# Kernel optimization log

Hardware: AMD Instinct MI355X
Metric: run time of the kernel (lower is better)

## Reference

```python
"""Two layers of a chunk-causal hybrid streaming-encoder trunk with parallel gated token mixers.

Each layer is one pre-RMSNorm mixer sub-layer. A single combined input projection feeds four
parallel branches, and each branch carries its own SiLU gate path:
  A: chunked spatial-gating MLP (gMLP), 4 channel groups, 128x128 position-mixing matrices
  B: multi-scale trailing-window pooling (PoolFormer), windows 2/4/8/16, per-group linear map
  C: multi-head latent attention (DeepSeek-V3) with compressed KV, decoupled rotary key, QK-norm
  D: stick-breaking attention (no softmax, no positional encoding), strictly causal
Each branch is mapped to D_MODEL and weighted by a per-channel sigmoid gate taken from the same
combined projection. The gated branches are summed and passed through one output projection.
After the mixer, a gated per-layer input embedding is added to the residual stream.

Inputs:  x (BATCH, SEQ, D_MODEL) f32, p (DEPTH, BATCH, SEQ, 256) f32,
         positions (BATCH, SEQ) int32, plus per-layer parameters stacked on a leading DEPTH axis.
Output:  (BATCH, SEQ, D_MODEL).
"""
import jax, jax.numpy as jnp
from jax import lax
import numpy as np

D_MODEL = 1024
BATCH = 4
SEQ = 8192
DEPTH = 2

CHUNK = 64
Q_BLOCK = 128
PLE_DIM = 256
EPS = 1e-6
NEG_INF = -1e30

SGU_WIDTH = 512
SGU_GROUPS = 4
SGU_GROUP_DIM = SGU_WIDTH // SGU_GROUPS
SGU_BLOCK = 128
POOL_WINDOWS = (2, 4, 8, 16)
POOL_WIDTH = 512
POOL_GROUPS = len(POOL_WINDOWS)
POOL_GROUP_DIM = POOL_WIDTH // POOL_GROUPS
MLA_HEADS = 4
MLA_NOPE = 128
MLA_ROPE = 64
MLA_QK = MLA_NOPE + MLA_ROPE
MLA_V = 128
MLA_WIDTH = MLA_HEADS * MLA_V
MLA_Q_RANK = 256
MLA_KV_RANK = 128
ROPE_THETA = 10000.0
SB_HEADS = 4
SB_HEAD_DIM = 128
SB_WIDTH = SB_HEADS * SB_HEAD_DIM

N_BRANCH = 4
IN_SIZES = (SGU_WIDTH, SGU_WIDTH, SGU_WIDTH,
            POOL_WIDTH, POOL_WIDTH,
            MLA_Q_RANK, MLA_KV_RANK, MLA_ROPE, MLA_WIDTH,
            SB_WIDTH, SB_WIDTH, SB_WIDTH, SB_WIDTH,
            N_BRANCH * D_MODEL)
N_IN = sum(IN_SIZES)


def rms_norm(x, g):
    xf = x.astype(jnp.float32)
    y = xf * lax.rsqrt(jnp.mean(xf * xf, axis=-1, keepdims=True) + EPS)
    return (y * g.astype(jnp.float32)).astype(x.dtype)


def layer_norm(x, g, b):
    xf = x.astype(jnp.float32)
    mu = jnp.mean(xf, axis=-1, keepdims=True)
    xc = xf - mu
    y = xc * lax.rsqrt(jnp.mean(xc * xc, axis=-1, keepdims=True) + EPS)
    return (y * g.astype(jnp.float32) + b.astype(jnp.float32)).astype(x.dtype)


def apply_rope(x, positions):
    half = x.shape[-1] // 2
    freqs = ROPE_THETA ** (-jnp.arange(half, dtype=jnp.float32) / half)
    ang = positions.astype(jnp.float32)[:, :, None] * freqs
    cos = jnp.cos(ang)[:, :, None, :]
    sin = jnp.sin(ang)[:, :, None, :]
    xf = x.astype(jnp.float32)
    x1, x2 = xf[..., :half], xf[..., half:]
    return jnp.concatenate([x1 * cos - x2 * sin, x2 * cos + x1 * sin], axis=-1).astype(x.dtype)


def sweep_query_blocks(block_fn, q):
    b, s, h, d = q.shape
    nb = s // Q_BLOCK
    qb = q.reshape(b, nb, Q_BLOCK, h, d).transpose(1, 0, 2, 3, 4)
    out = lax.map(block_fn, (qb, jnp.arange(nb)))
    return out.transpose(1, 0, 2, 3, 4).reshape(b, s, h, out.shape[-1])


def spatial_gating(u, v, ln_g, ln_b, w_s, b_s):
    b, s, _ = v.shape
    v = layer_norm(v, ln_g, ln_b)
    nb = s // SGU_BLOCK
    vb = v.reshape(b, nb, SGU_BLOCK, SGU_GROUPS, SGU_GROUP_DIM)
    pos_chunk = jnp.arange(SGU_BLOCK) // CHUNK
    mask = pos_chunk[None, :] <= pos_chunk[:, None]
    w = jnp.where(mask[None], w_s, jnp.zeros_like(w_s))
    mixed = jnp.einsum('gts,bnsgc->bntgc', w, vb) + b_s.T[None, None, :, :, None]
    return u * mixed.reshape(b, s, SGU_WIDTH)


def multiscale_pool(xb, w_pool, scale):
    b, s, _ = xb.shape
    xf = xb.astype(jnp.float32).reshape(b, s, POOL_GROUPS, POOL_GROUP_DIM)
    cs = jnp.cumsum(xf, axis=1)
    t = jnp.arange(s)
    pooled = []
    for g, win in enumerate(POOL_WINDOWS):
        csg = cs[:, :, g]
        lagged = jnp.pad(csg, ((0, 0), (win, 0), (0, 0)))[:, :s]
        count = jnp.minimum(t + 1, win).astype(jnp.float32)[None, :, None]
        pooled.append((csg - lagged) / count - xf[:, :, g])
    pooled = jnp.stack(pooled, axis=2)
    y = jnp.einsum('bsgc,gcd->bsgd', pooled, w_pool.astype(jnp.float32)).reshape(b, s, POOL_WIDTH)
    return (y * scale.astype(jnp.float32)).astype(xb.dtype)


def latent_attention(c_q, c_kv, c_kr, positions, cq_g, w_uq, ckv_g, w_ukv, qn_g, kn_g):
    b, s, _ = c_q.shape
    q = (rms_norm(c_q, cq_g) @ w_uq).reshape(b, s, MLA_HEADS, MLA_QK)
    kv = (rms_norm(c_kv, ckv_g) @ w_ukv).reshape(b, s, MLA_HEADS, MLA_NOPE + MLA_V)
    k_nope, v = kv[..., :MLA_NOPE], kv[..., MLA_NOPE:]
    k_rope = jnp.broadcast_to(c_kr[:, :, None, :], (b, s, MLA_HEADS, MLA_ROPE))
    k = jnp.concatenate([k_nope, k_rope], axis=-1)
    q = rms_norm(q, qn_g)
    k = rms_norm(k, kn_g)
    q = jnp.concatenate([q[..., :MLA_NOPE], apply_rope(q[..., MLA_NOPE:], positions)], axis=-1)
    k = jnp.concatenate([k[..., :MLA_NOPE], apply_rope(k[..., MLA_NOPE:], positions)], axis=-1)
    qf, kf, vf = q.astype(jnp.float32), k.astype(jnp.float32), v.astype(jnp.float32)
    key_chunk = jnp.arange(s) // CHUNK
    scale = MLA_QK ** -0.5

    def block(args):
        qi, i = args
        sc = jnp.einsum('bqhd,bkhd->bhqk', qi, kf) * scale
        q_chunk = (i * Q_BLOCK + jnp.arange(Q_BLOCK)) // CHUNK
        mask = key_chunk[None, :] <= q_chunk[:, None]
        w = jax.nn.softmax(jnp.where(mask, sc, NEG_INF), axis=-1)
        return jnp.einsum('bhqk,bkhd->bqhd', w, vf)

    o = sweep_query_blocks(block, qf)
    return o.reshape(b, s, MLA_WIDTH).astype(c_q.dtype)


def stick_breaking_attention(q, k, v):
    b, s, _ = q.shape
    qf = q.astype(jnp.float32).reshape(b, s, SB_HEADS, SB_HEAD_DIM)
    kf = k.astype(jnp.float32).reshape(b, s, SB_HEADS, SB_HEAD_DIM)
    vf = v.astype(jnp.float32).reshape(b, s, SB_HEADS, SB_HEAD_DIM)
    key_pos = jnp.arange(s)
    scale = SB_HEAD_DIM ** -0.5

    def block(args):
        qi, i = args
        z = jnp.einsum('bqhd,bkhd->bhqk', qi, kf) * scale
        q_pos = i * Q_BLOCK + jnp.arange(Q_BLOCK)
        strict = key_pos[None, :] < q_pos[:, None]
        log_keep = jnp.where(strict, jax.nn.log_sigmoid(-z), 0.0)
        after = lax.cumsum(log_keep, axis=3, reverse=True) - log_keep
        a = jnp.where(strict, jnp.exp(jax.nn.log_sigmoid(z) + after), 0.0)
        return jnp.einsum('bhqk,bkhd->bqhd', a, vf)

    o = sweep_query_blocks(block, qf)
    return o.reshape(b, s, SB_WIDTH).astype(q.dtype)


def setup_inputs(seed: int = 0) -> dict:
    key = jax.random.key(seed)
    ks = jax.random.split(key, 32)
    f32 = jnp.float32

    def nrm(k, shape, scale):
        return jax.random.normal(k, shape, f32) * scale

    def gain(k, shape):
        return 1.0 + 0.05 * jax.random.normal(k, shape, f32)

    x = jax.random.normal(ks[0], (BATCH, SEQ, D_MODEL), f32)
    p = jax.random.normal(ks[1], (DEPTH, BATCH, SEQ, PLE_DIM), f32)
    offsets = jax.random.randint(ks[2], (BATCH, 1), 0, 4096, dtype=jnp.int32)
    positions = (jnp.arange(SEQ, dtype=jnp.int32)[None, :] + offsets).astype(jnp.int32)
    return {
        'x': x,
        'p': p,
        'positions': positions,
        'norm_g': gain(ks[3], (DEPTH, D_MODEL)),
        'w_in': nrm(ks[4], (DEPTH, D_MODEL, N_IN), D_MODEL ** -0.5),
        'ln_v_g': gain(ks[5], (DEPTH, SGU_WIDTH)),
        'ln_v_b': nrm(ks[6], (DEPTH, SGU_WIDTH), 0.02),
        'sgu_w': nrm(ks[7], (DEPTH, SGU_GROUPS, SGU_BLOCK, SGU_BLOCK), SGU_BLOCK ** -0.5),
        'sgu_b': 1.0 + 0.1 * jax.random.normal(ks[8], (DEPTH, SGU_GROUPS, SGU_BLOCK), f32),
        'w_a_out': nrm(ks[9], (DEPTH, SGU_WIDTH, D_MODEL), SGU_WIDTH ** -0.5),
        'pool_w': nrm(ks[10], (DEPTH, POOL_GROUPS, POOL_GROUP_DIM, POOL_GROUP_DIM), POOL_GROUP_DIM ** -0.5),
        'pool_scale': 1.0 + 0.1 * jax.random.normal(ks[11], (DEPTH, POOL_WIDTH), f32),
        'w_b_out': nrm(ks[12], (DEPTH, POOL_WIDTH, D_MODEL), POOL_WIDTH ** -0.5),
        'cq_norm_g': gain(ks[13], (DEPTH, MLA_Q_RANK)),
        'w_uq': nrm(ks[14], (DEPTH, MLA_Q_RANK, MLA_HEADS * MLA_QK), MLA_Q_RANK ** -0.5),
        'ckv_norm_g': gain(ks[15], (DEPTH, MLA_KV_RANK)),
        'w_ukv': nrm(ks[16], (DEPTH, MLA_KV_RANK, MLA_HEADS * (MLA_NOPE + MLA_V)), MLA_KV_RANK ** -0.5),
        'q_norm_g': gain(ks[17], (DEPTH, MLA_QK)),
        'k_norm_g': gain(ks[18], (DEPTH, MLA_QK)),
        'w_c_out': nrm(ks[19], (DEPTH, MLA_WIDTH, D_MODEL), MLA_WIDTH ** -0.5),
        'w_d_out': nrm(ks[20], (DEPTH, SB_WIDTH, D_MODEL), SB_WIDTH ** -0.5),
        'w_o': nrm(ks[21], (DEPTH, D_MODEL, D_MODEL), D_MODEL ** -0.5),
        'w_ple': nrm(ks[22], (DEPTH, PLE_DIM, D_MODEL), PLE_DIM ** -0.5),
        'ple_norm_g': gain(ks[23], (DEPTH, D_MODEL)),
        'w_ple_gate': nrm(ks[24], (DEPTH, D_MODEL, D_MODEL), D_MODEL ** -0.5),
    }


def reference(x, p, positions, norm_g, w_in, ln_v_g, ln_v_b, sgu_w, sgu_b, w_a_out,
              pool_w, pool_scale, w_b_out, cq_norm_g, w_uq, ckv_norm_g, w_ukv,
              q_norm_g, k_norm_g, w_c_out, w_d_out, w_o, w_ple, ple_norm_g, w_ple_gate):
    b, s, d = x.shape
    split_at = [int(o) for o in np.cumsum(IN_SIZES)[:-1]]
    for i in range(DEPTH):
        h = rms_norm(x, norm_g[i])
        proj = h @ w_in[i]
        (a_u, a_v, a_z, b_x, b_z, c_q, c_kv, c_kr, c_z,
         d_q, d_k, d_v, d_z, gates) = jnp.split(proj, split_at, axis=-1)

        y_a = (spatial_gating(a_u, a_v, ln_v_g[i], ln_v_b[i], sgu_w[i], sgu_b[i])
               * jax.nn.silu(a_z)) @ w_a_out[i]
        y_b = (multiscale_pool(b_x, pool_w[i], pool_scale[i]) * jax.nn.silu(b_z)) @ w_b_out[i]
        y_c = (latent_attention(c_q, c_kv, c_kr, positions, cq_norm_g[i], w_uq[i],
                                ckv_norm_g[i], w_ukv[i], q_norm_g[i], k_norm_g[i])
               * jax.nn.silu(c_z)) @ w_c_out[i]
        y_d = (stick_breaking_attention(d_q, d_k, d_v) * jax.nn.silu(d_z)) @ w_d_out[i]

        g = jax.nn.sigmoid(gates).reshape(b, s, N_BRANCH, d)
        branches = jnp.stack([y_a, y_b, y_c, y_d], axis=2)
        merged = jnp.sum(g * branches, axis=2)
        x = x + merged @ w_o[i]

        e = p[i] @ w_ple[i]
        x = x + jax.nn.sigmoid(rms_norm(x, ple_norm_g[i]) @ w_ple_gate[i]) * e
    return x
```

## Files before the change

kernel.hip:

```cpp
#include <hip/hip_runtime.h>
#include <hip/hip_cooperative_groups.h>
#include <cstdio>
namespace cg = cooperative_groups;

typedef unsigned short u16;
using bf16x8 = __attribute__((ext_vector_type(8))) short;
using f32x4 = __attribute__((ext_vector_type(4))) float;
using i32x4 = __attribute__((ext_vector_type(4))) int;
using u32x2 = __attribute__((ext_vector_type(2))) unsigned;
typedef __bf16 bf16x2_t __attribute__((ext_vector_type(2)));
typedef float f32x2_t __attribute__((ext_vector_type(2)));
#define DI __device__ __forceinline__
#define CBAR() asm volatile("" ::: "memory")
#define MFMA16(a, b, c) __builtin_amdgcn_mfma_f32_16x16x32_bf16((a), (b), (c), 0, 0, 0)

constexpr int T_TOK = 32768, SEQ = 8192, DM = 1024;
constexpr float EPS = 1e-6f;
constexpr size_t MiB = 1u << 20;
constexpr size_t OFF_W = 0, OFF_PB = 32 * MiB, OFF_HB = 48 * MiB, OFF_ACTA = 112 * MiB, OFF_ACTB = 144 * MiB,
                 OFF_ACTC = 176 * MiB, OFF_ACTD = 208 * MiB, OFF_PROJC = 240 * MiB, OFF_QRAW = 272 * MiB,
                 OFF_KC = 320 * MiB, OFF_VTC = 368 * MiB, OFF_PROJD = 400 * MiB, OFF_VTD = 464 * MiB,
                 OFF_ROPE = 496 * MiB, OFF_BAR = 504 * MiB, OFF_PROJA = 400 * MiB, OFF_PROJB = 464 * MiB, OFF_POOLED = 240 * MiB, OFF_MERGED = 272 * MiB;
constexpr size_t W_IN = 0, W_A = 9961472, W_B = W_A + 524288, W_C = W_B + 524288, W_D = W_C + 524288,
                 W_O = W_D + 524288, W_PLE = W_O + 1048576, W_G = W_PLE + 262144, W_UQ = W_G + 1048576,
// ... 737 lines not shown
  for (int kt = 0; kt < ntile; ++kt) {
    const int cur = kt & 1;
    if (kt + 1 < ntile) A_STAGE(cur ^ 1, kt + 1);
    if (kt <= my_last) {
      const char* Kb = shm + cur * BUF_B;
      const char* Vb = Kb + KT_B;
      f32x4 s[4][2];
#pragma unroll
      for (int i = 0; i < 4; ++i) { s[i][0] = f32x4{0.f, 0.f, 0.f, 0.f}; s[i][1] = f32x4{0.f, 0.f, 0.f, 0.f}; }
      const char* Kf = Kb + lds_byte<6>(fr, fq * 8);
      const char* Vf = Vb + lds_byte<2>(fr, fq * 8);
      bf16x8 kf[2][4], vf0[8], vf1[8];
#pragma unroll
      for (int sub = 0; sub < 4; ++sub) kf[0][sub] = *(const bf16x8*)(Kf + sub * 6144);
#pragma unroll
      for (int ks = 0; ks < 6; ++ks) {
        if (ks < 5) {
#pragma unroll
          for (int sub = 0; sub < 4; ++sub) kf[(ks + 1) & 1][sub] = *(const bf16x8*)(Kf + sub * 6144 + (ks + 1) * 1024);
        } else {
#pragma unroll
          for (int dvs = 0; dvs < 8; ++dvs) vf0[dvs] = *(const bf16x8*)(Vf + dvs * 2048);
        }
#pragma unroll
        for (int sub = 0; sub < 4; ++sub) {
          s[sub][0] = MFMA16(kf[ks & 1][sub], qf[0][ks], s[sub][0]);
          s[sub][1] = MFMA16(kf[ks & 1][sub], qf[1][ks], s[sub][1]);
        }
      }
      __builtin_amdgcn_sched_group_barrier(0x100, 4, 0);
#pragma unroll
      for (int i = 0; i < 20; ++i) { __builtin_amdgcn_sched_group_barrier(0x100, 1, 0); __builtin_amdgcn_sched_group_barrier(0x008, 2, 0); }
#pragma unroll
      for (int i = 0; i < 4; ++i) { __builtin_amdgcn_sched_group_barrier(0x100, 2, 0); __builtin_amdgcn_sched_group_barrier(0x008, 2, 0); }
      __builtin_amdgcn_sched_barrier(0);
      bf16x8 pf[2][2];
#pragma unroll
      for (int qs = 0; qs < 2; ++qs) {
#pragma unroll
        for (int kk = 0; kk < 2; ++kk) {
          float pv[8];
#pragma unroll
          for (int j = 0; j < 4; ++j) {
            pv[j] = __builtin_amdgcn_exp2f(s[2 * kk][qs][j] - B2);
            pv[4 + j] = __builtin_amdgcn_exp2f(s[2 * kk + 1][qs][j] - B2);
          }
          lsum[qs] += ((pv[0] + pv[1]) + (pv[2] + pv[3])) + ((pv[4] + pv[5]) + (pv[6] + pv[7]));
          i32x4 pk;
#pragma unroll
          for (int e = 0; e < 4; ++e) pk[e] = (int)pack2(pv[2 * e], pv[2 * e + 1]);
          pf[kk][qs] = __builtin_bit_cast(bf16x8, pk);
        }
      }
      __builtin_amdgcn_sched_barrier(0);
#pragma unroll
      for (int dvs = 0; dvs < 8; ++dvs) vf1[dvs] = *(const bf16x8*)(Vf + dvs * 2048 + 1024);
#pragma unroll
      for (int dvs = 0; dvs < 8; ++dvs) {
        o[dvs][0] = MFMA16(vf0[dvs], pf[0][0], o[dvs][0]);
        o[dvs][1] = MFMA16(vf0[dvs], pf[0][1], o[dvs][1]);
      }
#pragma unroll
      for (int dvs = 0; dvs < 8; ++dvs) {
        o[dvs][0] = MFMA16(vf1[dvs], pf[1][0], o[dvs][0]);
        o[dvs][1] = MFMA16(vf1[dvs], pf[1][1], o[dvs][1]);
      }
#pragma unroll
      for (int i = 0; i < 8; ++i) { __builtin_amdgcn_sched_group_barrier(0x100, 1, 0); __builtin_amdgcn_sched_group_barrier(0x008, 2, 0); }
      __builtin_amdgcn_sched_group_barrier(0x008, 16, 0);
      __builtin_amdgcn_sched_barrier(0);
    }
    asm volatile("s_waitcnt vmcnt(0)" ::: "memory");
    __syncthreads();
  }
#undef A_STAGE
  u16* actC = (u16*)(P.ws + OFF_ACTC);
#pragma unroll
  for (int qs = 0; qs < 2; ++qs) {
    float lt = lsum[qs];
    lt += __shfl_xor(lt, 16);
    lt += __shfl_xor(lt, 32);
    const float inv = 1.f / lt;
    u16* dp = actC + (size_t)(b * SEQ + q0 + qs * 16 + fr) * 512 + h * 128 + fq * 4;
#pragma unroll
    for (int dvs = 0; dvs < 8; ++dvs) {
      u32x2 gz = *(const u32x2*)(dp + dvs * 16);
      u32x2 ov = {pack2(o[dvs][qs][0] * inv * bflo(gz[0]), o[dvs][qs][1] * inv * bfhi(gz[0])),
                  pack2(o[dvs][qs][2] * inv * bflo(gz[1]), o[dvs][qs][3] * inv * bfhi(gz[1]))};
      if (!dry) *(u32x2*)(dp + dvs * 16) = ov;
    }
  }
}

DI void phase_attn_c(const Params& P, int l, char* shm, int dry) {
  const int lane = tid_() & 63;
  float gq = 0.f, gk = 0.f;
#pragma unroll
  for (int i = 0; i < 3; ++i) {
    gq = fmaxf(gq, fabsf(P.q_norm_g[l * 192 + lane + i * 64]));
    gk = fmaxf(gk, fabsf(P.k_norm_g[l * 192 + lane + i * 64]));
  }
#pragma unroll
  for (int o = 32; o > 0; o >>= 1) { gq = fmaxf(gq, __shfl_xor(gq, o)); gk = fmaxf(gk, __shfl_xor(gk, o)); }
  const float B2 = 13.856406460551018f * 1.4426950408889634f * gq * gk;
  for (int it = blockIdx.x; it < 256; it += gridDim.x) {
    const int bh = it >> 4, pr = it & 15, b = bh >> 2, h = bh & 3;
#pragma clang loop unroll(disable)
    for (int hf = 0; hf < 2; ++hf) attn_c_item(P, l, b, h, hf ? pr : 31 - pr, shm, B2, dry);
  }
}

DI void phase_sgu(const Params& P, int l, char* shm, int dry = 0) {
  const int tid = tid_(), wid = tid >> 6, lane = tid & 63, fr = lane & 15, fq = lane >> 4;
  u16* vT = (u16*)shm;
  float* st = (float*)(shm + 128 * 136 * 2);
  const u16* projA = (const u16*)(P.ws + OFF_PROJA);
  u16* actA = (u16*)(P.ws + OFF_ACTA);
  const u16* Wsgu = (const u16*)(P.ws + OFF_W) + W_SGU;
  const float* lng = P.ln_v_g + l * 512;
  const float* lnb = P.ln_v_b + l * 512;
  const float* sb = P.sgu_b + l * 512;
  for (int nb = blockIdx.x; nb < 256; nb += gridDim.x) {
    const int T0 = nb * 128;
    {
      const int tok = tid >> 2, qu = tid & 3;
      const u16* p = projA + (size_t)(T0 + tok) * 1024 + 512 + qu * 128;
      float s1 = 0.f, s2 = 0.f;
#pragma unroll
      for (int i = 0; i < 16; ++i) {
        i32x4 v = *(const i32x4*)(p + i * 8);
#pragma unroll
        for (int e = 0; e < 4; ++e) {
          float a = bflo((unsigned)v[e]), c = bfhi((unsigned)v[e]);
          s1 += a + c;
          s2 += a * a + c * c;
        }
      }
      s1 += __shfl_xor(s1, 1); s2 += __shfl_xor(s2, 1);
      s1 += __shfl_xor(s1, 2); s2 += __shfl_xor(s2, 2);
      const float mean = s1 * (1.f / 512.f);
      const float var = fmaxf(s2 * (1.f / 512.f) - mean * mean, 0.f);
      if (qu == 0) { st[tok] = mean; st[128 + tok] = rsqrtf(var + EPS); }
    }
    __syncthreads();
    for (int g = 0; g < 4; ++g) {
      {
        const int s = tid >> 2, cq = tid & 3;
        const float mean = st[s], rstd = st[128 + s];
        const u16* p = projA + (size_t)(T0 + s) * 1024 + 512 + g * 128 + cq * 32;
#pragma unroll
        for (int i = 0; i < 4; ++i) {
          i32x4 v = *(const i32x4*)(p + i * 8);
#pragma unroll
          for (int e = 0; e < 4; ++e) {
            const int c = cq * 32 + i * 8 + 2 * e;
            float a = (bflo((unsigned)v[e]) - mean) * rstd * lng[g * 128 + c] + lnb[g * 128 + c];
            float d = (bfhi((unsigned)v[e]) - mean) * rstd * lng[g * 128 + c + 1] + lnb[g * 128 + c + 1];
            vT[c * 136 + s] = f2bf(a);
            vT[(c + 1) * 136 + s] = f2bf(d);
          }
        }
      }
      __syncthreads();
      f32x4 acc[8];
#pragma unroll
      for (int i = 0; i < 8; ++i) acc[i] = f32x4{0.f, 0.f, 0.f, 0.f};
      const u16* wp = Wsgu + (size_t)(g * 128 + wid * 16 + fr) * 128 + fq * 8;
#pragma unroll
      for (int ks = 0; ks < 4; ++ks) {
        bf16x8 af = *(const bf16x8*)(wp + ks * 32);
#pragma unroll
        for (int ns = 0; ns < 8; ++ns) {
          bf16x8 bfr = *(const bf16x8*)(vT + (ns * 16 + fr) * 136 + ks * 32 + fq * 8);
          acc[ns] = MFMA16(bfr, af, acc[ns]);
        }
      }
      {
        const int tl = wid * 16 + fr;
        const float bias = sb[g * 128 + tl];
        float* mx = (float*)(shm + 36864);
#pragma unroll
        for (int ns = 0; ns < 8; ++ns) {
          f32x4 v = acc[ns];
          v[0] += bias; v[1] += bias; v[2] += bias; v[3] += bias;
          *(f32x4*)(mx + tl * 132 + ns * 16 + fq * 4) = v;
        }
      }
      __syncthreads();
      {
        const float* mx = (const float*)(shm + 36864);
#pragma unroll
        for (int i = 0; i < 4; ++i) {
          const int chunk = tid + i * 512, tl = chunk >> 4, c8 = (chunk & 15) * 8, tt = T0 + tl;
          const f32x4 m0 = *(const f32x4*)(mx + tl * 132 + c8), m1 = *(const f32x4*)(mx + tl * 132 + c8 + 4);
          const i32x4 u = *(const i32x4*)(projA + (size_t)tt * 1024 + g * 128 + c8);
          u16* d = actA + (size_t)tt * 512 + g * 128 + c8;
          const i32x4 zg = *(const i32x4*)d;
          i32x4 o;
          o[0] = (int)pack2(bflo((unsigned)u[0]) * m0[0] * bflo((unsigned)zg[0]), bfhi((unsigned)u[0]) * m0[1] * bfhi((unsigned)zg[0]));
          o[1] = (int)pack2(bflo((unsigned)u[1]) * m0[2] * bflo((unsigned)zg[1]), bfhi((unsigned)u[1]) * m0[3] * bfhi((unsigned)zg[1]));
          o[2] = (int)pack2(bflo((unsigned)u[2]) * m1[0] * bflo((unsigned)zg[2]), bfhi((unsigned)u[2]) * m1[1] * bfhi((unsigned)zg[2]));
          o[3] = (int)pack2(bflo((unsigned)u[3]) * m1[2] * bflo((unsigned)zg[3]), bfhi((unsigned)u[3]) * m1[3] * bfhi((unsigned)zg[3]));
          if (!dry) *(i32x4*)d = o;
        }
      }
      __syncthreads();
    }
  }
}

DI void phase_pooled(const Params& P) {
  const u16* projB = (const u16*)(P.ws + OFF_PROJB);
  u16* pooled = (u16*)(P.ws + OFF_POOLED);
  const int gtid = blockIdx.x * 512 + tid_(), gn = gridDim.x * 512;
  for (int it = gtid; it < (T_TOK / 16) * 64; it += gn) {
    const int seg = it >> 6, c8 = it & 63, g = c8 >> 4, win = 2 << g, t0 = seg * 16, s0 = t0 & 8191;
    const u16* base = projB + (size_t)t0 * 512 + c8 * 8;
    float run[8];
#pragma unroll
    for (int e = 0; e < 8; ++e) run[e] = 0.f;
    for (int j = 1; j < win; ++j) {
      if (s0 - j >= 0) {
        const i32x4 v = *(const i32x4*)(base - (size_t)j * 512);
#pragma unroll
        for (int e = 0; e < 4; ++e) { run[2 * e] += bflo((unsigned)v[e]); run[2 * e + 1] += bfhi((unsigned)v[e]); }
      }
    }
#pragma unroll 4
    for (int i = 0; i < 16; ++i) {
      const i32x4 v = *(const i32x4*)(base + (size_t)i * 512);
      float x0[8];
#pragma unroll
      for (int e = 0; e < 4; ++e) {
        x0[2 * e] = bflo((unsigned)v[e]); x0[2 * e + 1] = bfhi((unsigned)v[e]);
        run[2 * e] += x0[2 * e]; run[2 * e + 1] += x0[2 * e + 1];
      }
      const int s = s0 + i;
      const float inv = 1.f / (float)min(s + 1, win);
      i32x4 o;
#pragma unroll
      for (int e = 0; e < 4; ++e) o[e] = (int)pack2(run[2 * e] * inv - x0[2 * e], run[2 * e + 1] * inv - x0[2 * e + 1]);
      *(i32x4*)(pooled + (size_t)(t0 + i) * 512 + c8 * 8) = o;
      if (s - win + 1 >= 0) {
        const i32x4 w = *(const i32x4*)(base + (size_t)(i - win + 1) * 512);
#pragma unroll
        for (int e = 0; e < 4; ++e) { run[2 * e] -= bflo((unsigned)w[e]); run[2 * e + 1] -= bfhi((unsigned)w[e]); }
      }
    }
  }
}

DI void phase_pool_gemm(const Params& P, char* shm) {
  const u16* pooled = (const u16*)(P.ws + OFF_POOLED);
  const u16* W = (const u16*)(P.ws + OFF_W) + W_POOL;
  u16* actB = (u16*)(P.ws + OFF_ACTB);
  const int tid = tid_(), lane = tid & 63, wid = tid >> 6, wr = wid >> 2, wc = wid & 3, fr = lane & 15, fq = lane >> 4;
  for (int tl = blockIdx.x; tl < 128 * 2; tl += gridDim.x) {
    int pm, pn;
    tile_map(tl, 128, 2, pm, pn);
    const int brow = pm * 256, bcol = pn * 256;
    f32x4 acc[8][4];
    gemm_main<8, 4>(acc, pooled + (size_t)brow * 512, 512, W + (size_t)bcol * 512, 512, 512, shm);
#pragma unroll
    for (int m = 0; m < 8; ++m)
#pragma unroll
      for (int n = 0; n < 4; ++n) {
        const int row = wr * 128 + m * 16 + fr, col = wc * 64 + n * 16 + fq * 4;
        u32x2 o = {pack2(acc[m][n][0], acc[m][n][1]), pack2(acc[m][n][2], acc[m][n][3])};
        *(u32x2*)(shm + row * 528 + col * 2) = o;
      }
    __syncthreads();
#pragma unroll 4
    for (int i = 0; i < 16; ++i) {
      const int chunk = tid_() + i * 512, row = chunk >> 5, c8 = (chunk & 31) * 8;
      const i32x4 v = *(const i32x4*)(shm + row * 528 + c8 * 2);
      u16* d = actB + (size_t)(brow + row) * 512 + bcol + c8;
      const i32x4 g = *(const i32x4*)d;
      i32x4 o;
#pragma unroll
      for (int e = 0; e < 4; ++e)
        o[e] = (int)pack2(bflo((unsigned)v[e]) * bflo((unsigned)g[e]), bfhi((unsigned)v[e]) * bfhi((unsigned)g[e]));
      *(i32x4*)d = o;
    }
    __syncthreads();
  }
}

DI void phase_outproj(const Params& P, char* shm) {
  constexpr int TILE_A = 32768, STAGE = 49152, NS = 96;
  const u16* hb = (const u16*)(P.ws + OFF_HB);
  const u16* W = (const u16*)(P.ws + OFF_W);
  u16* merged = (u16*)(P.ws + OFF_MERGED);
  const int tid = tid_(), lane = tid & 63, wid = tid >> 6, wr = wid >> 2, wc = wid & 3, fr = lane & 15, fq = lane >> 4;
  int sR0, sC0;
  stage_rc<2>(wid * 1024 + lane * 16, sR0, sC0);
  const int p1024 = sR0 * 1024 + sC0, p512 = sR0 * 512 + sC0;
  const int a_off = lds_byte<2>(fr, fq * 8) + wr * (8 * 2048);
  const int b_off = lds_byte<2>(fr, fq * 8) + wc * (2 * 2048);
  for (int tl = blockIdx.x; tl < 128 * 8; tl += gridDim.x) {
    int pm, pn;
    tile_map(tl, 128, 8, pm, pn);
    const int brow = pm * 256, bcol = pn * 128;
    f32x4 sum[8][2], acc[8][2];
    unsigned gp[8][2][2];
#pragma unroll
    for (int m = 0; m < 8; ++m)
#pragma unroll
      for (int n = 0; n < 2; ++n) {
        sum[m][n] = f32x4{0.f, 0.f, 0.f, 0.f};
      }
#define O_ISSUE(xs, rs_, buf)                                                                              \
  do {                                                                                                     \
    const bool gate_ = (rs_) < 16;                                                                         \
    const u16* Ab_ = gate_ ? hb + (size_t)brow * DM                                                        \
                           : (const u16*)(P.ws + OFF_ACTA + (size_t)(xs) * 32 * MiB) + (size_t)brow * 512; \
    const u16* Bb_ = gate_ ? W + W_IN + (size_t)(WR_GATE + (xs) * 1024 + bcol) * DM                        \
                           : W + W_A + (size_t)(xs) * 524288 + (size_t)bcol * 512;                         \
    const int ld_ = gate_ ? 1024 : 512, p0_ = gate_ ? p1024 : p512, kt_ = gate_ ? (rs_) : (rs_) - 16;      \
    _Pragma("unroll") for (int i = 0; i < 4; ++i) __builtin_amdgcn_global_load_lds(                        \
        (const unsigned*)(Ab_ + (p0_ + i * 64 * ld_ + kt_ * 64)),                                          \
        (unsigned*)(shm + (buf) * STAGE + wid * 1024 + i * 8192), 16, 0, 0);                               \
    _Pragma("unroll") for (int i = 0; i < 2; ++i) __builtin_amdgcn_global_load_lds(                        \
        (const unsigned*)(Bb_ + (p0_ + i * 64 * ld_ + kt_ * 64)),                                          \
        (unsigned*)(shm + (buf) * STAGE + TILE_A + wid * 1024 + i * 8192), 16, 0, 0);                      \
  } while (0)
    O_ISSUE(0, 0, 0);
    O_ISSUE(0, 1, 1);
    asm volatile("s_waitcnt vmcnt(6)" ::: "memory");
    asm volatile("s_waitcnt lgkmcnt(0)" ::: "memory");
    __builtin_amdgcn_s_barrier();
    int cur = 0, nxt = 2;
#define O_COMPUTE()                                                                                        \
  do {                                                                                                     \
    const char* sA = shm + cur * STAGE;                                                                    \
    const char* sB = sA + TILE_A;                                                                          \
    _Pragma("unroll") for (int ks = 0; ks < 2; ++ks) {                                                     \
      bf16x8 Bf[2];                                                                                        \
      _Pragma("unroll") for (int n = 0; n < 2; ++n) Bf[n] = *(const bf16x8*)(sB + b_off + n * 2048 + ks * 1024); \
      _Pragma("unroll") for (int mg = 0; mg < 2; ++mg) {                                                   \
        bf16x8 At[4];                                                                                      \
        _Pragma("unroll") for (int m = 0; m < 4; ++m)                                                      \
            At[m] = *(const bf16x8*)(sA + a_off + (mg * 4 + m) * 2048 + ks * 1024);                        \
        _Pragma("unroll") for (int m = 0; m < 4; ++m) _Pragma("unroll") for (int n = 0; n < 2; ++n)        \
            acc[mg * 4 + m][n] = MFMA16(Bf[n], At[m], acc[mg * 4 + m][n]);                                 \
        if (mg == 0) __builtin_amdgcn_sched_group_barrier(0x100, 6, 0);                                    \
        else __builtin_amdgcn_sched_group_barrier(0x100, 4, 0);                                            \
        __builtin_amdgcn_sched_group_barrier(0x008, 8, 0);                                                 \
        __builtin_amdgcn_sched_barrier(0);                                                                 \
      }                                                                                                    \
    }                                                                                                      \
  } while (0)
#define O_ROTATE()                                                                                         \
  do {                                                                                                     \
    asm volatile("s_waitcnt lgkmcnt(0)" ::: "memory");                                                     \
    __builtin_amdgcn_s_barrier();                                                                          \
    cur = (cur == 2) ? 0 : cur + 1;                                                                        \
    nxt = (nxt == 2) ? 0 : nxt + 1;                                                                        \
  } while (0)
#pragma clang loop unroll(disable)
    for (int x = 0; x < 4; ++x) {
#pragma unroll
      for (int m = 0; m < 8; ++m) { acc[m][0] = f32x4{0.f, 0.f, 0.f, 0.f}; acc[m][1] = f32x4{0.f, 0.f, 0.f, 0.f}; }
#pragma clang loop unroll(disable)
      for (int r = 0; r < 16; ++r) {
        O_ISSUE(x, r + 2, nxt);
        O_COMPUTE();
        asm volatile("s_waitcnt vmcnt(6)" ::: "memory");
        O_ROTATE();
      }
#pragma unroll
      for (int m = 0; m < 8; ++m)
#pragma unroll
        for (int n = 0; n < 2; ++n) {
          gp[m][n][0] = pack2(sigmoidf_(acc[m][n][0]), sigmoidf_(acc[m][n][1]));
          gp[m][n][1] = pack2(sigmoidf_(acc[m][n][2]), sigmoidf_(acc[m][n][3]));
          acc[m][n] = f32x4{0.f, 0.f, 0.f, 0.f};
        }
#pragma clang loop unroll(disable)
      for (int q = 0; q < 8; ++q) {
        const bool more = (q < 6) || (x < 3);
        if (q < 6) O_ISSUE(x, 18 + q, nxt);
        else if (x < 3) O_ISSUE(x + 1, q - 6, nxt);
        O_COMPUTE();
        if (more) asm volatile("s_waitcnt vmcnt(6)" ::: "memory");
        else asm volatile("s_waitcnt vmcnt(0)" ::: "memory");
        O_ROTATE();
      }
#pragma unroll
      for (int m = 0; m < 8; ++m)
#pragma unroll
        for (int n = 0; n < 2; ++n) {
          sum[m][n][0] += bflo(gp[m][n][0]) * acc[m][n][0];
          sum[m][n][1] += bfhi(gp[m][n][0]) * acc[m][n][1];
          sum[m][n][2] += bflo(gp[m][n][1]) * acc[m][n][2];
          sum[m][n][3] += bfhi(gp[m][n][1]) * acc[m][n][3];
        }
    }
#undef O_COMPUTE
#undef O_ROTATE
#undef O_ISSUE
#pragma unroll
    for (int m = 0; m < 8; ++m)
#pragma unroll
      for (int n = 0; n < 2; ++n) {
        const int row = wr * 128 + m * 16 + fr, col = wc * 32 + n * 16 + fq * 4;
        u32x2 o = {pack2(sum[m][n][0], sum[m][n][1]), pack2(sum[m][n][2], sum[m][n][3])};
        *(u32x2*)(shm + row * 272 + col * 2) = o;
      }
    __syncthreads();
#pragma unroll
    for (int i = 0; i < 8; ++i) {
      const int chunk = tid_() + i * 512, row = chunk >> 4, c8 = (chunk & 15) * 8;
      const i32x4 v = *(const i32x4*)(shm + row * 272 + c8 * 2);
      *(i32x4*)(merged + (size_t)(brow + row) * DM + bcol + c8) = v;
    }
    __syncthreads();
  }
}

DI void phase_wo(const Params& P, const float* xin, char* shm) {
  const u16* merged = (const u16*)(P.ws + OFF_MERGED);
  const u16* W = (const u16*)(P.ws + OFF_W) + W_O;
  const int tid = tid_(), lane = tid & 63, wid = tid >> 6, wr = wid >> 2, wc = wid & 3, fr = lane & 15, fq = lane >> 4;
  for (int tl = blockIdx.x; tl < 128 * 4; tl += gridDim.x) {
    int pm, pn;
    tile_map(tl, 128, 4, pm, pn);
    const int brow = pm * 256, bcol = pn * 256;
    f32x4 acc[8][4];
    gemm_main<8, 4>(acc, merged + (size_t)brow * DM, DM, W + (size_t)bcol * DM, DM, DM, shm);
#pragma unroll
    for (int ps = 0; ps < 2; ++ps) {
      if (wr == ps) {
#pragma unroll
        for (int m = 0; m < 8; ++m)
#pragma unroll
          for (int n = 0; n < 4; ++n) {
            const int row = m * 16 + fr, col = wc * 64 + n * 16 + fq * 4;
            *(f32x4*)(shm + row * 1040 + col * 4) = acc[m][n];
          }
      }
      __syncthreads();
#pragma unroll 4
      for (int i = 0; i < 16; ++i) {
        const int chunk = tid_() + i * 512, row = chunk >> 6, c4 = (chunk & 63) * 4;
        const f32x4 v = *(const f32x4*)(shm + row * 1040 + c4 * 4);
        const size_t off = (size_t)(brow + ps * 128 + row) * DM + bcol + c4;
        const f32x4 xv = *(const f32x4*)(xin + off);
        *(f32x4*)(P.out + off) = xv + v;
      }
      __syncthreads();
    }
  }
}

DI void phase_ple(const Params& P, char* shm) {
  const u16* hb = (const u16*)(P.ws + OFF_HB);
  const u16* pb = (const u16*)(P.ws + OFF_PB);
  const u16* W = (const u16*)(P.ws + OFF_W);
  const int tid = tid_(), lane = tid & 63, wid = tid >> 6, wr = wid >> 2, wc = wid & 3, fr = lane & 15, fq = lane >> 4;
  for (int tl = blockIdx.x; tl < 128 * 8; tl += gridDim.x) {
    int pm, pn;
    tile_map(tl, 128, 8, pm, pn);
    const int brow = pm * 256, bcol = pn * 128;
    f32x4 e[8][2], acc[8][2];
    {
      constexpr int TILE_A = 32768, STAGE = 49152;
      int sR0, sC0;
      stage_rc<2>(wid * 1024 + lane * 16, sR0, sC0);
      const int p1024 = sR0 * 1024 + sC0, p256 = sR0 * 256 + sC0;
      const int a_off = lds_byte<2>(fr, fq * 8) + wr * (8 * 2048);
      const int b_off = lds_byte<2>(fr, fq * 8) + wc * (2 * 2048);
#define P_ISSUE(rs_, buf)                                                                                  \
  do {                                                                                                     \
    const bool e_ = (rs_) < 4;                                                                             \
    const u16* Ab_ = e_ ? pb + (size_t)brow * 256 : hb + (size_t)brow * DM;                                \
    const u16* Bb_ = e_ ? W + W_PLE + (size_t)bcol * 256 : W + W_G + (size_t)bcol * DM;                    \
    const int ld_ = e_ ? 256 : 1024, p0_ = e_ ? p256 : p1024, kt_ = e_ ? (rs_) : (rs_) - 4;                \
    _Pragma("unroll") for (int i = 0; i < 4; ++i) __builtin_amdgcn_global_load_lds(                        \
        (const unsigned*)(Ab_ + (p0_ + i * 64 * ld_ + kt_ * 64)),                                          \
        (unsigned*)(shm + (buf) * STAGE + wid * 1024 + i * 8192), 16, 0, 0);                               \
    _Pragma("unroll") for (int i = 0; i < 2; ++i) __builtin_amdgcn_global_load_lds(                        \
        (const unsigned*)(Bb_ + (p0_ + i * 64 * ld_ + kt_ * 64)),                                          \
        (unsigned*)(shm + (buf) * STAGE + TILE_A + wid * 1024 + i * 8192), 16, 0, 0);                      \
  } while (0)
#define P_COMPUTE()                                                                                        \
  do {                                                                                                     \
    const char* sA = shm + cur * STAGE;                                                                    \
    const char* sB = sA + TILE_A;                                                                          \
    _Pragma("unroll") for (int ks = 0; ks < 2; ++ks) {                                                     \
      bf16x8 Bf[2];                                                                                        \
      _Pragma("unroll") for (int n = 0; n < 2; ++n) Bf[n] = *(const bf16x8*)(sB + b_off + n * 2048 + ks * 1024); \
      _Pragma("unroll") for (int mg = 0; mg < 2; ++mg) {                                                   \
        bf16x8 At[4];                                                                                      \
        _Pragma("unroll") for (int m = 0; m < 4; ++m)                                                      \
            At[m] = *(const bf16x8*)(sA + a_off + (mg * 4 + m) * 2048 + ks * 1024);                        \
        _Pragma("unroll") for (int m = 0; m < 4; ++m) _Pragma("unroll") for (int n = 0; n < 2; ++n)        \
            acc[mg * 4 + m][n] = MFMA16(Bf[n], At[m], acc[mg * 4 + m][n]);                                 \
        if (mg == 0) __builtin_amdgcn_sched_group_barrier(0x100, 6, 0);                                    \
        else __builtin_amdgcn_sched_group_barrier(0x100, 4, 0);                                            \
        __builtin_amdgcn_sched_group_barrier(0x008, 8, 0);                                                 \
        __builtin_amdgcn_sched_barrier(0);                                                                 \
      }                                                                                                    \
    }                                                                                                      \
  } while (0)
#define P_ROTATE()                                                                                         \
  do {                                                                                                     \
    asm volatile("s_waitcnt lgkmcnt(0)" ::: "memory");                                                     \
    __builtin_amdgcn_s_barrier();                                                                          \
    cur = (cur == 2) ? 0 : cur + 1;                                                                        \
    nxt = (nxt == 2) ? 0 : nxt + 1;                                                                        \
  } while (0)
      P_ISSUE(0, 0);
      P_ISSUE(1, 1);
      asm volatile("s_waitcnt vmcnt(6)" ::: "memory");
      asm volatile("s_waitcnt lgkmcnt(0)" ::: "memory");
      __builtin_amdgcn_s_barrier();
      int cur = 0, nxt = 2;
#pragma unroll
      for (int m = 0; m < 8; ++m) { acc[m][0] = f32x4{0.f, 0.f, 0.f, 0.f}; acc[m][1] = f32x4{0.f, 0.f, 0.f, 0.f}; }
#pragma clang loop unroll(disable)
      for (int r = 0; r < 4; ++r) {
        P_ISSUE(r + 2, nxt);
        P_COMPUTE();
        asm volatile("s_waitcnt vmcnt(6)" ::: "memory");
        P_ROTATE();
      }
#pragma unroll
      for (int m = 0; m < 8; ++m)
#pragma unroll
        for (int n = 0; n < 2; ++n) { e[m][n] = acc[m][n]; acc[m][n] = f32x4{0.f, 0.f, 0.f, 0.f}; }
#pragma clang loop unroll(disable)
      for (int q = 0; q < 16; ++q) {
        if (q < 14) P_ISSUE(q + 6, nxt);
        P_COMPUTE();
        if (q < 14) asm volatile("s_waitcnt vmcnt(6)" ::: "memory");
        else asm volatile("s_waitcnt vmcnt(0)" ::: "memory");
        P_ROTATE();
      }
#undef P_ISSUE
#undef P_COMPUTE
#undef P_ROTATE
    }
#pragma unroll
    for (int m = 0; m < 8; ++m)
#pragma unroll
      for (int n = 0; n < 2; ++n) {
        const int row = wr * 128 + m * 16 + fr, col = wc * 32 + n * 16 + fq * 4;
        f32x4 v;
#pragma unroll
        for (int j = 0; j < 4; ++j) v[j] = sigmoidf_(acc[m][n][j]) * e[m][n][j];
        *(f32x4*)(shm + row * 528 + col * 4) = v;
      }
    __syncthreads();
#pragma unroll 4
    for (int i = 0; i < 16; ++i) {
      const int chunk = tid_() + i * 512, row = chunk >> 5, c4 = (chunk & 31) * 4;
      const f32x4 v = *(const f32x4*)(shm + row * 528 + c4 * 4);
      float* d = P.out + (size_t)(brow + row) * DM + bcol + c4;
      *(f32x4*)d = *(const f32x4*)d + v;
    }
    __syncthreads();
  }
}

DI void gbar(char* ws, int idx) {
  unsigned* cnt = (unsigned*)(ws + OFF_BAR) + idx * 64;
  asm volatile("s_waitcnt vmcnt(0)" ::: "memory");
  __syncthreads();
  if (threadIdx.x == 0) {
    __builtin_amdgcn_fence(__ATOMIC_RELEASE, "agent");
    asm volatile("s_waitcnt vmcnt(0)" ::: "memory");
    __hip_atomic_fetch_add(cnt, 1u, __ATOMIC_RELAXED, __HIP_MEMORY_SCOPE_AGENT);
    while (__hip_atomic_load(cnt, __ATOMIC_RELAXED, __HIP_MEMORY_SCOPE_AGENT) < gridDim.x) __builtin_amdgcn_s_sleep(1);
    __builtin_amdgcn_fence(__ATOMIC_ACQUIRE, "agent");
    asm volatile("s_waitcnt vmcnt(0)" ::: "memory");
  }
  __syncthreads();
}
DI unsigned xb_ld(unsigned* p) { return __hip_atomic_load(p, __ATOMIC_RELAXED, __HIP_MEMORY_SCOPE_AGENT); }
DI unsigned xb_add(unsigned* p, unsigned v) { return __hip_atomic_fetch_add(p, v, __ATOMIC_RELAXED, __HIP_MEMORY_SCOPE_AGENT); }
DI void xbar(char* ws, unsigned gen, unsigned xcc, unsigned nloc, unsigned nx) {
  unsigned* bar = (unsigned*)(ws + OFF_BAR);
  asm volatile("s_waitcnt vmcnt(0)" ::: "memory");
  __syncthreads();
  if (threadIdx.x == 0) {
    const unsigned old = xb_add(&bar[5120 + 64 * xcc], 1u);
    if (old == gen * nloc - 1u) {
      __builtin_amdgcn_fence(__ATOMIC_RELEASE, "agent");
      asm volatile("s_waitcnt vmcnt(0)" ::: "memory");
      const unsigned t = xb_add(&bar[7168], 1u);
      if (t == gen * nx - 1u) __hip_atomic_store(&bar[7232], gen, __ATOMIC_RELAXED, __HIP_MEMORY_SCOPE_AGENT);
      else while (xb_ld(&bar[7232]) < gen) __builtin_amdgcn_s_sleep(1);
      __hip_atomic_store(&bar[6144 + 64 * xcc], gen, __ATOMIC_RELAXED, __HIP_MEMORY_SCOPE_AGENT);
    } else {
      while (xb_ld(&bar[6144 + 64 * xcc]) < gen) __builtin_amdgcn_s_sleep(1);
    }
    __builtin_amdgcn_fence(__ATOMIC_ACQUIRE, "agent");
    asm volatile("s_waitcnt vmcnt(0)" ::: "memory");
  }
  __syncthreads();
}

#ifndef PROBE
#define PROBE 0
#endif
#define PH(...)                                                     \
  {                                                                 \
    Params Q = P;                                                   \
    asm volatile("" : "+s"(Q.ws), "+s"(Q.out), "+s"(Q.x));        \
    __VA_ARGS__;                                                    \
  }
__global__ void __launch_bounds__(512) fwd_megakernel(Params P) {
  __shared__ __attribute__((aligned(1024))) char shm[148480];
  cg::grid_group grid = cg::this_grid();
  const unsigned xcc = (unsigned)__builtin_amdgcn_s_getreg((3 << 11) | 20) & 0xFu;
  if (threadIdx.x == 0) xb_add((unsigned*)(P.ws + OFF_BAR) + 4096 + 64 * xcc, 1u);
  gbar(P.ws, 63);
  unsigned nloc = 0, nx = 0, bgen = 0;
  {
    unsigned* bar = (unsigned*)(P.ws + OFF_BAR);
    nloc = xb_ld(&bar[4096 + 64 * xcc]);
#pragma unroll
    for (int j = 0; j < 16; ++j) nx += (xb_ld(&bar[4096 + 64 * j]) != 0u) ? 1u : 0u;
  }
#define GSYNC(k) xbar(P.ws, ++bgen, xcc, nloc, nx)
  if (P.ws == nullptr) grid.sync();
#pragma clang loop unroll(disable)
  for (int l = 0; l < 2; ++l) {
#if PROBE == 7
    PH(phase_prep(Q, l, shm));
    PH(phase_rope(Q));
    PH(phase_norm(l == 0 ? Q.x : Q.out, (u16*)(Q.ws + OFF_HB)));
    GSYNC(0);
#endif
#if PROBE == 10
    for (int r = 0; r < 10; ++r) GSYNC(1);
#endif
    PH(phase_prep(Q, l, shm));
    if (l == 0) PH(phase_rope(Q));
    PH(phase_norm(l == 0 ? Q.x : Q.out, (u16*)(Q.ws + OFF_HB)));
    GSYNC(2);
#if PROBE == 3
    PH(phase_inproj<0>(Q, shm));
    PH(phase_inproj<1>(Q, shm));
    GSYNC(3);
#endif
    PH(phase_inproj<0>(Q, shm));
    PH(phase_inproj<1>(Q, shm));
    GSYNC(4);
    PH(phase_attn_d(Q, shm));
    PH(phase_mla_up(Q, l, shm));
    GSYNC(5);
#if PROBE == 8
    { int dry = 1; asm volatile("" : "+s"(dry)); PH(phase_kprep(Q, l, dry)); GSYNC(6); }
#endif
#if PROBE == 11
    { int dry = 1; asm volatile("" : "+s"(dry)); PH(phase_attn_d(Q, shm, dry)); GSYNC(7); }
#endif
#if PROBE == 1
    { int dry = 1; asm volatile("" : "+s"(dry)); PH(phase_attn_c(Q, l, shm, dry)); GSYNC(9); }
#endif
    PH(phase_attn_c(Q, l, shm, 0));
#if PROBE == 3
    PH(phase_inproj<2>(Q, shm));
    PH(phase_inproj<3>(Q, shm));
    GSYNC(11);
#endif
    PH(phase_inproj<2>(Q, shm));
    PH(phase_inproj<3>(Q, shm));
    GSYNC(12);
#if PROBE == 9
    { int dry = 1; asm volatile("" : "+s"(dry)); PH(phase_sgu(Q, l, shm, dry)); GSYNC(13); }
#endif
#if PROBE == 12
    PH(phase_pooled(Q)); GSYNC(14);
#endif
    PH(phase_sgu(Q, l, shm));
    PH(phase_pooled(Q));
    GSYNC(15);
    PH(phase_pool_gemm(Q, shm));
    GSYNC(16);
#if PROBE == 2
    PH(phase_outproj(Q, shm));
    GSYNC(17);
#endif
    PH(phase_outproj(Q, shm));
    GSYNC(18);
    PH(phase_wo(Q, l == 0 ? Q.x : Q.out, shm));
    GSYNC(19);
    PH(phase_norm(Q.out, (u16*)(Q.ws + OFF_HB)));
    GSYNC(20);
    PH(phase_ple(Q, shm));
    GSYNC(21);
  }
}

extern "C" void kernel_launch(void* const* d_in, const int* in_sizes, int n_in, void* d_out, int out_size,
                              void* d_ws, size_t ws_size, hipStream_t stream) {
  static int grid_blocks = 0;
  if (!grid_blocks) {
    int dev = 0, cus = 0, per_cu = 0;
    hipGetDevice(&dev);
    hipDeviceGetAttribute(&cus, hipDeviceAttributeMultiprocessorCount, dev);
    hipOccupancyMaxActiveBlocksPerMultiprocessor(&per_cu, fwd_megakernel, 512, 0);
    if (per_cu < 1) per_cu = 1;
    grid_blocks = cus * per_cu;
    if (grid_blocks > 256) grid_blocks = 256;
    grid_blocks &= ~7;
  }
  Params P{};
  P.x = (const float*)d_in[0]; P.p = (const float*)d_in[1]; P.pos = (const int*)d_in[2];
  P.norm_g = (const float*)d_in[3]; P.w_in = (const float*)d_in[4]; P.ln_v_g = (const float*)d_in[5];
  P.ln_v_b = (const float*)d_in[6]; P.sgu_w = (const float*)d_in[7]; P.sgu_b = (const float*)d_in[8];
  P.w_a_out = (const float*)d_in[9]; P.pool_w = (const float*)d_in[10]; P.pool_scale = (const float*)d_in[11];
  P.w_b_out = (const float*)d_in[12]; P.cq_norm_g = (const float*)d_in[13]; P.w_uq = (const float*)d_in[14];
  P.ckv_norm_g = (const float*)d_in[15]; P.w_ukv = (const float*)d_in[16]; P.q_norm_g = (const float*)d_in[17];
  P.k_norm_g = (const float*)d_in[18]; P.w_c_out = (const float*)d_in[19]; P.w_d_out = (const float*)d_in[20];
  P.w_o = (const float*)d_in[21]; P.w_ple = (const float*)d_in[22]; P.ple_norm_g = (const float*)d_in[23];
  P.w_ple_gate = (const float*)d_in[24];
  P.out = (float*)d_out; P.ws = (char*)d_ws;
  hipMemsetAsync((char*)d_ws + OFF_BAR, 0, 32768, stream);
  void* args[] = {&P};
  hipError_t e = hipLaunchCooperativeKernel((void*)fwd_megakernel, dim3(grid_blocks), dim3(512), args, 0, stream);
  if (e != hipSuccess) fprintf(stderr, "cooperative launch failed: %s (grid %d)\n", hipGetErrorString(e), grid_blocks);
}
```

Baseline: 4.036 ms.

## Quantize branch gates to u8, reorder outproj MFMA schedule, reuse gemm_main for PLE

The output-projection phase now holds the per-branch sigmoid gates as 8-bit fixed-point values packed four per register instead of bf16 pairs. This halves the registers the gates occupy, at the cost of coarser gate precision (1/255 steps). The MFMA/LDS-read schedule in the outproj inner loop is restructured so A-fragment reads interleave with MFMAs. The PLE phase's hand-written pipelined GEMM is replaced by two calls to a generic gemm_main helper. That helper drops the single continuous prefetch stream across the two GEMMs, which may add a pipeline refill.

```diff
diff --git a/kernel.hip b/kernel.hip
--- a/kernel.hip
+++ b/kernel.hip
@@ -1063,7 +1063,7 @@
     tile_map(tl, 128, 8, pm, pn);
     const int brow = pm * 256, bcol = pn * 128;
     f32x4 sum[8][2], acc[8][2];
-    unsigned gp[8][2][2];
+    unsigned gq[8][2];
 #pragma unroll
     for (int m = 0; m < 8; ++m)
 #pragma unroll
@@ -1096,19 +1096,22 @@
     const char* sA = shm + cur * STAGE;                                                                    \
     const char* sB = sA + TILE_A;                                                                          \
     _Pragma("unroll") for (int ks = 0; ks < 2; ++ks) {                                                     \
-      bf16x8 Bf[2];                                                                                        \
+      bf16x8 Bf[2], A0[4], A1[4];                                                                          \
       _Pragma("unroll") for (int n = 0; n < 2; ++n) Bf[n] = *(const bf16x8*)(sB + b_off + n * 2048 + ks * 1024); \
-      _Pragma("unroll") for (int mg = 0; mg < 2; ++mg) {                                                   \
-        bf16x8 At[4];                                                                                      \
-        _Pragma("unroll") for (int m = 0; m < 4; ++m)                                                      \
-            At[m] = *(const bf16x8*)(sA + a_off + (mg * 4 + m) * 2048 + ks * 1024);                        \
-        _Pragma("unroll") for (int m = 0; m < 4; ++m) _Pragma("unroll") for (int n = 0; n < 2; ++n)        \
-            acc[mg * 4 + m][n] = MFMA16(Bf[n], At[m], acc[mg * 4 + m][n]);                                 \
-        if (mg == 0) __builtin_amdgcn_sched_group_barrier(0x100, 6, 0);                                    \
-        else __builtin_amdgcn_sched_group_barrier(0x100, 4, 0);                                            \
-        __builtin_amdgcn_sched_group_barrier(0x008, 8, 0);                                                 \
-        __builtin_amdgcn_sched_barrier(0);                                                                 \
+      _Pragma("unroll") for (int m = 0; m < 4; ++m) A0[m] = *(const bf16x8*)(sA + a_off + m * 2048 + ks * 1024); \
+      _Pragma("unroll") for (int m = 0; m < 4; ++m) A1[m] = *(const bf16x8*)(sA + a_off + (4 + m) * 2048 + ks * 1024); \
+      _Pragma("unroll") for (int m = 0; m < 4; ++m) _Pragma("unroll") for (int n = 0; n < 2; ++n)          \
+          acc[m][n] = MFMA16(Bf[n], A0[m], acc[m][n]);                                                     \
+      _Pragma("unroll") for (int m = 0; m < 4; ++m) _Pragma("unroll") for (int n = 0; n < 2; ++n)          \
+          acc[4 + m][n] = MFMA16(Bf[n], A1[m], acc[4 + m][n]);                                             \
+                             \
+      __builtin_amdgcn_sched_group_barrier(0x100, 6, 0);                                                   \
+      _Pragma("unroll") for (int i = 0; i < 4; ++i) {                                                      \
+        __builtin_amdgcn_sched_group_barrier(0x100, 1, 0);                                                 \
+        __builtin_amdgcn_sched_group_barrier(0x008, 2, 0);                                                 \
       }                                                                                                    \
+      __builtin_amdgcn_sched_group_barrier(0x008, 8, 0);                                                   \
+      __builtin_amdgcn_sched_barrier(0);                                                                   \
     }                                                                                                      \
   } while (0)
 #define O_ROTATE()                                                                                         \
@@ -1133,8 +1136,12 @@
       for (int m = 0; m < 8; ++m)
 #pragma unroll
         for (int n = 0; n < 2; ++n) {
-          gp[m][n][0] = pack2(sigmoidf_(acc[m][n][0]), sigmoidf_(acc[m][n][1]));
-          gp[m][n][1] = pack2(sigmoidf_(acc[m][n][2]), sigmoidf_(acc[m][n][3]));
+          unsigned q = 0u;
+          q = __builtin_amdgcn_cvt_pk_u8_f32(sigmoidf_(acc[m][n][0]) * 255.f, 0, q);
+          q = __builtin_amdgcn_cvt_pk_u8_f32(sigmoidf_(acc[m][n][1]) * 255.f, 1, q);
+          q = __builtin_amdgcn_cvt_pk_u8_f32(sigmoidf_(acc[m][n][2]) * 255.f, 2, q);
+          q = __builtin_amdgcn_cvt_pk_u8_f32(sigmoidf_(acc[m][n][3]) * 255.f, 3, q);
+          gq[m][n] = q;
           acc[m][n] = f32x4{0.f, 0.f, 0.f, 0.f};
         }
 #pragma clang loop unroll(disable)
@@ -1151,10 +1158,11 @@
       for (int m = 0; m < 8; ++m)
 #pragma unroll
         for (int n = 0; n < 2; ++n) {
-          sum[m][n][0] += bflo(gp[m][n][0]) * acc[m][n][0];
-          sum[m][n][1] += bfhi(gp[m][n][0]) * acc[m][n][1];
-          sum[m][n][2] += bflo(gp[m][n][1]) * acc[m][n][2];
-          sum[m][n][3] += bfhi(gp[m][n][1]) * acc[m][n][3];
+          const unsigned q = gq[m][n];
+          sum[m][n][0] += ((float)(q & 0xffu) * (1.f / 255.f)) * acc[m][n][0];
+          sum[m][n][1] += ((float)((q >> 8) & 0xffu) * (1.f / 255.f)) * acc[m][n][1];
+          sum[m][n][2] += ((float)((q >> 16) & 0xffu) * (1.f / 255.f)) * acc[m][n][2];
+          sum[m][n][3] += ((float)(q >> 24) * (1.f / 255.f)) * acc[m][n][3];
         }
     }
 #undef O_COMPUTE
@@ -1224,84 +1232,8 @@
     tile_map(tl, 128, 8, pm, pn);
     const int brow = pm * 256, bcol = pn * 128;
     f32x4 e[8][2], acc[8][2];
-    {
-      constexpr int TILE_A = 32768, STAGE = 49152;
-      int sR0, sC0;
-      stage_rc<2>(wid * 1024 + lane * 16, sR0, sC0);
-      const int p1024 = sR0 * 1024 + sC0, p256 = sR0 * 256 + sC0;
-      const int a_off = lds_byte<2>(fr, fq * 8) + wr * (8 * 2048);
-      const int b_off = lds_byte<2>(fr, fq * 8) + wc * (2 * 2048);
-#define P_ISSUE(rs_, buf)                                                                                  \
-  do {                                                                                                     \
-    const bool e_ = (rs_) < 4;                                                                             \
-    const u16* Ab_ = e_ ? pb + (size_t)brow * 256 : hb + (size_t)brow * DM;                                \
-    const u16* Bb_ = e_ ? W + W_PLE + (size_t)bcol * 256 : W + W_G + (size_t)bcol * DM;                    \
-    const int ld_ = e_ ? 256 : 1024, p0_ = e_ ? p256 : p1024, kt_ = e_ ? (rs_) : (rs_) - 4;                \
-    _Pragma("unroll") for (int i = 0; i < 4; ++i) __builtin_amdgcn_global_load_lds(                        \
-        (const unsigned*)(Ab_ + (p0_ + i * 64 * ld_ + kt_ * 64)),                                          \
-        (unsigned*)(shm + (buf) * STAGE + wid * 1024 + i * 8192), 16, 0, 0);                               \
-    _Pragma("unroll") for (int i = 0; i < 2; ++i) __builtin_amdgcn_global_load_lds(                        \
-        (const unsigned*)(Bb_ + (p0_ + i * 64 * ld_ + kt_ * 64)),                                          \
-        (unsigned*)(shm + (buf) * STAGE + TILE_A + wid * 1024 + i * 8192), 16, 0, 0);                      \
-  } while (0)
-#define P_COMPUTE()                                                                                        \
-  do {                                                                                                     \
-    const char* sA = shm + cur * STAGE;                                                                    \
-    const char* sB = sA + TILE_A;                                                                          \
-    _Pragma("unroll") for (int ks = 0; ks < 2; ++ks) {                                                     \
-      bf16x8 Bf[2];                                                                                        \
-      _Pragma("unroll") for (int n = 0; n < 2; ++n) Bf[n] = *(const bf16x8*)(sB + b_off + n * 2048 + ks * 1024); \
-      _Pragma("unroll") for (int mg = 0; mg < 2; ++mg) {                                                   \
-        bf16x8 At[4];                                                                                      \
-        _Pragma("unroll") for (int m = 0; m < 4; ++m)                                                      \
-            At[m] = *(const bf16x8*)(sA + a_off + (mg * 4 + m) * 2048 + ks * 1024);                        \
-        _Pragma("unroll") for (int m = 0; m < 4; ++m) _Pragma("unroll") for (int n = 0; n < 2; ++n)        \
-            acc[mg * 4 + m][n] = MFMA16(Bf[n], At[m], acc[mg * 4 + m][n]);                                 \
-        if (mg == 0) __builtin_amdgcn_sched_group_barrier(0x100, 6, 0);                                    \
-        else __builtin_amdgcn_sched_group_barrier(0x100, 4, 0);                                            \
-        __builtin_amdgcn_sched_group_barrier(0x008, 8, 0);                                                 \
-        __builtin_amdgcn_sched_barrier(0);                                                                 \
-      }                                                                                                    \
-    }                                                                                                      \
-  } while (0)
-#define P_ROTATE()                                                                                         \
-  do {                                                                                                     \
-    asm volatile("s_waitcnt lgkmcnt(0)" ::: "memory");                                                     \
-    __builtin_amdgcn_s_barrier();                                                                          \
-    cur = (cur == 2) ? 0 : cur + 1;                                                                        \
-    nxt = (nxt == 2) ? 0 : nxt + 1;                                                                        \
-  } while (0)
-      P_ISSUE(0, 0);
-      P_ISSUE(1, 1);
-      asm volatile("s_waitcnt vmcnt(6)" ::: "memory");
-      asm volatile("s_waitcnt lgkmcnt(0)" ::: "memory");
-      __builtin_amdgcn_s_barrier();
-      int cur = 0, nxt = 2;
-#pragma unroll
-      for (int m = 0; m < 8; ++m) { acc[m][0] = f32x4{0.f, 0.f, 0.f, 0.f}; acc[m][1] = f32x4{0.f, 0.f, 0.f, 0.f}; }
-#pragma clang loop unroll(disable)
-      for (int r = 0; r < 4; ++r) {
-        P_ISSUE(r + 2, nxt);
-        P_COMPUTE();
-        asm volatile("s_waitcnt vmcnt(6)" ::: "memory");
-        P_ROTATE();
-      }
-#pragma unroll
-      for (int m = 0; m < 8; ++m)
-#pragma unroll
-        for (int n = 0; n < 2; ++n) { e[m][n] = acc[m][n]; acc[m][n] = f32x4{0.f, 0.f, 0.f, 0.f}; }
-#pragma clang loop unroll(disable)
-      for (int q = 0; q < 16; ++q) {
-        if (q < 14) P_ISSUE(q + 6, nxt);
-        P_COMPUTE();
-        if (q < 14) asm volatile("s_waitcnt vmcnt(6)" ::: "memory");
-        else asm volatile("s_waitcnt vmcnt(0)" ::: "memory");
-        P_ROTATE();
-      }
-#undef P_ISSUE
-#undef P_COMPUTE
-#undef P_ROTATE
-    }
+    gemm_main<8, 2>(e, pb + (size_t)brow * 256, 256, W + W_PLE + (size_t)bcol * 256, 256, 256, shm);
+    gemm_main<8, 2>(acc, hb + (size_t)brow * DM, DM, W + W_G + (size_t)bcol * DM, DM, DM, shm);
 #pragma unroll
     for (int m = 0; m < 8; ++m)
 #pragma unroll
```

After: 4.021 ms. No clear change (-0.4%).
